# Performance work log

Hardware: AMD Instinct MI355X
Metric: run time of the kernel (lower is better)

The kernel has to match this reference:

```python
"""Two-layer hybrid decoder trunk (interleaved + parallel token mixers, adaLN conditioning).

Layer 0 (even): one combined input projection -> [pool channels | q | k | v | SiLU gate];
  mixer A = causal multi-scale pooling (windows 2/4/8/16 over 4 channel groups, pool - identity,
  per-group linear map, per-channel scale), mixer B = strictly causal stick-breaking attention
  (16 heads x 64, no softmax, no positional encoding, swept in 128-query blocks). Branch outputs are
  concatenated, multiplied by SiLU(gate) and sent through one output projection.
Layer 1 (odd): mixer C = short gated convolution y = B * conv3(C * h), times SiLU(gate), output projection.
Every layer: x <- x + (1 + g_c) * Mixer(RMSNorm(x) * (1 + s_c) + m_c), where (m_c, s_c, g_c) come from the
per-sequence conditioning vector c. Final RMSNorm.

Inputs: x (BATCH, SEQ, D_MODEL) float32, c (BATCH, D_MODEL) float32, plus parameters.
Output: (BATCH, SEQ, D_MODEL).
"""
import jax, jax.numpy as jnp
from jax import lax
import numpy as np

D_MODEL = 1024
BATCH = 8
SEQ = 4096
DEPTH = 2

EXPAND = 2
D_INNER = EXPAND * D_MODEL
D_POOL = D_INNER // 2
D_SB = D_INNER - D_POOL
POOL_WINDOWS = (2, 4, 8, 16)
N_POOL_GROUPS = len(POOL_WINDOWS)
POOL_GROUP = D_POOL // N_POOL_GROUPS
SB_HEAD_DIM = 64
SB_HEADS = D_SB // SB_HEAD_DIM
SB_BLOCK = 128
CONV_WIDTH = 3
D_CONV = D_INNER
D_IN_EVEN = D_POOL + 3 * D_SB + D_INNER
D_IN_ODD = 3 * D_CONV + D_INNER
N_EVEN = (DEPTH + 1) // 2
N_ODD = DEPTH // 2
EPS = 1e-6


def rmsnorm(x, g):
    xf = x.astype(jnp.float32)
    y = xf * lax.rsqrt(jnp.mean(xf * xf, axis=-1, keepdims=True) + EPS)
    return (y * g.astype(jnp.float32)).astype(x.dtype)


def adaln_params(c, w, b):
    m = jax.nn.silu(c) @ w + b
    shift, scale, gate = jnp.split(m, 3, axis=-1)
    return shift[:, None, :], scale[:, None, :], gate[:, None, :]


def pool_mixer(u, w_grp, scale):
    bsz, s, _ = u.shape
    uf = u.astype(jnp.float32)
    cs = jnp.cumsum(uf, axis=1)
    pos = jnp.arange(s, dtype=jnp.float32)
    outs = []
    for gi, w in enumerate(POOL_WINDOWS):
        sl = slice(gi * POOL_GROUP, (gi + 1) * POOL_GROUP)
        cg = cs[..., sl]
        prev = jnp.pad(cg, ((0, 0), (w, 0), (0, 0)))[:, :s]
        count = jnp.minimum(pos + 1.0, float(w))[None, :, None]
        outs.append((cg - prev) / count - uf[..., sl])
    p = jnp.stack(outs, axis=2).astype(u.dtype)
    y = jnp.einsum('bsgc,gcd->bsgd', p, w_grp).reshape(bsz, s, D_POOL)
    return y * scale


def stick_breaking_attention(q, k, v):
    bsz, s, _, _ = q.shape
    qh, kh, vh = (jnp.swapaxes(t, 1, 2) for t in (q, k, v))
    inv_sqrt = 1.0 / np.sqrt(SB_HEAD_DIM).astype(np.float32)
    outs = []
    for blk in range(s // SB_BLOCK):
        q0 = blk * SB_BLOCK
        end = q0 + SB_BLOCK
        qb = qh[:, :, q0:end]
        kb = kh[:, :, :end]
        vb = vh[:, :, :end]
        z = jnp.einsum('bhqd,bhkd->bhqk', qb, kb).astype(jnp.float32) * inv_sqrt
        q_pos = jnp.arange(q0, end)[:, None]
        k_pos = jnp.arange(end)[None, :]
        causal = k_pos < q_pos
        log_fail = jnp.where(causal, -jax.nn.softplus(z), 0.0)
        after = lax.cumsum(log_fail, axis=3, reverse=True) - log_fail
        a = jnp.where(causal, jnp.exp(jax.nn.log_sigmoid(z) + after), 0.0)
        outs.append(jnp.einsum('bhqk,bhkd->bhqd', a.astype(vb.dtype), vb))
    o = jnp.concatenate(outs, axis=2)
    return jnp.swapaxes(o, 1, 2).reshape(bsz, s, SB_HEADS * SB_HEAD_DIM)


def even_mixer(h, w_in, pool_w, pool_scale, w_out):
    bsz, s, _ = h.shape
    proj = h @ w_in
    u_pool, q, k, v, gate = jnp.split(
        proj, [D_POOL, D_POOL + D_SB, D_POOL + 2 * D_SB, D_POOL + 3 * D_SB], axis=-1)
    y_pool = pool_mixer(u_pool, pool_w, pool_scale)
    shp = (bsz, s, SB_HEADS, SB_HEAD_DIM)
    y_sb = stick_breaking_attention(q.reshape(shp), k.reshape(shp), v.reshape(shp))
    y = jnp.concatenate([y_pool, y_sb], axis=-1) * jax.nn.silu(gate)
    return y @ w_out


def odd_mixer(h, w_in, conv_w, conv_b, w_out):
    s = h.shape[1]
    proj = h @ w_in
    gb, gc, u, gate = jnp.split(proj, [D_CONV, 2 * D_CONV, 3 * D_CONV], axis=-1)
    u = gc * u
    up = jnp.pad(u, ((0, 0), (CONV_WIDTH - 1, 0), (0, 0)))
    conv = conv_b + sum(up[:, j:j + s] * conv_w[j] for j in range(CONV_WIDTH))
    y = gb * conv * jax.nn.silu(gate)
    return y @ w_out


def setup_inputs(seed: int = 0) -> dict:
    key = jax.random.key(seed)
    ks = jax.random.split(key, 16)
    f32 = jnp.float32
    D = D_MODEL
    nrm = lambda k, shp, sc: jax.random.normal(k, shp, f32) * sc
    return {
        "x": nrm(ks[0], (BATCH, SEQ, D), 1.0),
        "c": nrm(ks[1], (BATCH, D), 1.0),
        "norm_g": 1.0 + nrm(ks[2], (DEPTH, D), 0.02),
        "ada_w": nrm(ks[3], (DEPTH, D, 3 * D), 0.1 * D ** -0.5),
        "ada_b": nrm(ks[4], (DEPTH, 3 * D), 0.01),
        "even_w_in": nrm(ks[5], (N_EVEN, D, D_IN_EVEN), D ** -0.5),
        "pool_w": nrm(ks[6], (N_EVEN, N_POOL_GROUPS, POOL_GROUP, POOL_GROUP), POOL_GROUP ** -0.5),
        "pool_scale": 1.0 + nrm(ks[7], (N_EVEN, D_POOL), 0.02),
        "even_w_out": nrm(ks[8], (N_EVEN, D_INNER, D), D_INNER ** -0.5),
        "odd_w_in": nrm(ks[9], (N_ODD, D, D_IN_ODD), D ** -0.5),
        "conv_w": nrm(ks[10], (N_ODD, CONV_WIDTH, D_CONV), CONV_WIDTH ** -0.5),
        "conv_b": nrm(ks[11], (N_ODD, D_CONV), 0.01),
        "odd_w_out": nrm(ks[12], (N_ODD, D_INNER, D), D_INNER ** -0.5),
        "final_g": 1.0 + nrm(ks[13], (D,), 0.02),
    }


def reference(x, c, norm_g, ada_w, ada_b, even_w_in, pool_w, pool_scale, even_w_out,
              odd_w_in, conv_w, conv_b, odd_w_out, final_g):
    for i in range(DEPTH):
        shift, scale, gate = adaln_params(c, ada_w[i], ada_b[i])
        h = rmsnorm(x, norm_g[i]) * (1.0 + scale) + shift
        j = i // 2
        if i % 2 == 0:
            y = even_mixer(h, even_w_in[j], pool_w[j], pool_scale[j], even_w_out[j])
        else:
            y = odd_mixer(h, odd_w_in[j], conv_w[j], conv_b[j], odd_w_out[j])
        x = x + ((1.0 + gate) * y).astype(x.dtype)
    return rmsnorm(x, final_g)
```

## Files before the change

kernel.hip:

```cpp
#include <hip/hip_runtime.h>
#include <hip/hip_cooperative_groups.h>
#include <cstdio>
#include <cstdint>
namespace pg8 {
#define PG8_LAS __attribute__((address_space(3)))
typedef unsigned short bf16_t;
typedef short bf16x8 __attribute__((ext_vector_type(8)));
typedef float f32x4 __attribute__((ext_vector_type(4)));
typedef unsigned u32x4 __attribute__((ext_vector_type(4)));
constexpr int BM = 256, BK = 64, HALF = 128, HTB = HALF * BK * 2  , STAGE_BYTES = 8 * HTB, NXCD = 8, WGM = 8;

__host__ __device__ __forceinline__ int lds_byte(int r, int c) { const int st = (r >> 4) * 2 + (c >> 5), rr = r & 15, cc = c & 31, ob = rr * 64 + cc * 2; return st * 1024 + (ob ^ (((ob >> 9) & 1) << 5)); }
__host__ __device__ __forceinline__ void stage_rc(int b, int& R, int& C) { const int st = b / 1024, sb = b % 1024, swz = sb ^ (((sb >> 9) & 1) << 5); R = (st >> 1) * 16 + swz / 64; C = (st & 1) * 32 + (swz % 64) / 2; }
__host__ __device__ __forceinline__ int perm32(int rho) { const int n = rho >> 4, i = rho & 15; return 8 * (i >> 2) + 4 * n + (i & 3); }

struct Unit { int pm, pn; };
struct Gemm { const bf16_t* A; const bf16_t* Bt; int M, N, K; };

struct StaticOrder {
    int nM, nN, nwg, G, c;
    __host__ __device__ void init(int M, int N, int G_, int c_) { nM = M / BM; nN = N / BM; nwg = nM * nN; G = G_; c = c_; }
    __host__ __device__ bool next(int i, Unit& u) const {
        const long L = (long)i * G + c; if (L >= nwg) return false;
        int wgid = (int)L; { const int q = nwg / NXCD, r = nwg % NXCD, xcd = wgid % NXCD, off = wgid / NXCD; wgid = (xcd < r ? xcd * (q + 1) : r * (q + 1) + (xcd - r) * q) + off; }
// ... 186 lines not shown
        } else {
            XB_SPIN(xb_ld(&bar[XB_XGEN(b.x)]) == gen, bar);
            __builtin_amdgcn_fence(__ATOMIC_ACQUIRE, "agent");
            asm volatile("s_waitcnt vmcnt(0)" ::: "memory");
        }
    }
    __syncthreads();
}

namespace cg = cooperative_groups;
namespace mk {
using pg8::bf16_t; using pg8::bf16x8; using pg8::f32x4; using pg8::u32x4; using pg8::Unit; using pg8::Gemm;
typedef float f32x16 __attribute__((ext_vector_type(16)));
typedef float f32x2 __attribute__((ext_vector_type(2)));
typedef unsigned u32x2 __attribute__((ext_vector_type(2)));
typedef __bf16 bf16x2_t __attribute__((ext_vector_type(2)));

constexpr int D = 1024, NB = 8, S = 4096, M = NB * S, NT = 512;
constexpr float EPS = 1e-6f, LOG2E = 1.4426950408889634f, QSCALE = 0.125f * 1.4426950408889634f;
constexpr size_t MiB = 1ull << 20;
constexpr size_t WS_MOD = 0;
constexpr size_t WS_BAR = 200704;
constexpr size_t WS_W0A = 256 * 1024;
constexpr size_t WS_WV  = WS_W0A + 10 * MiB;
constexpr size_t WS_WO0 = WS_WV + 2 * MiB;
constexpr size_t WS_WP  = WS_WO0 + 4 * MiB;
constexpr size_t WS_W1  = WS_WP + MiB / 2;
constexpr size_t WS_WO1 = WS_W1 + 16 * MiB;
constexpr size_t WS_H   = WS_WO1 + 4 * MiB;
constexpr size_t WS_BIG = WS_H + 64 * MiB;
constexpr size_t WS_U = WS_BIG, WS_Q = WS_BIG + 64 * MiB, WS_K = WS_BIG + 128 * MiB, WS_VT = WS_BIG + 192 * MiB, WS_G = WS_BIG + 256 * MiB;
constexpr size_t WS_UP = WS_BIG, WS_G1 = WS_BIG + 128 * MiB;
constexpr size_t WS_END = WS_BIG + 384 * MiB;

struct Args { const float* in[14]; float* out; unsigned char* ws; int ph_lo, ph_hi; };

#define MK_DI __device__ __forceinline__
MK_DI unsigned pk(float lo, float hi) { f32x2 v = {lo, hi}; return __builtin_bit_cast(unsigned, __builtin_convertvector(v, bf16x2_t)); }
MK_DI float bflo(unsigned w) { return __uint_as_float(w << 16); }
MK_DI float bfhi(unsigned w) { return __uint_as_float(w & 0xffff0000u); }
MK_DI float silu_f(float v) { return v * __builtin_amdgcn_rcpf(1.0f + __builtin_amdgcn_exp2f(-v * LOG2E)); }
MK_DI void unpack8(const u32x4 w, float (&f)[8]) { f[0] = bflo(w.x); f[1] = bfhi(w.x); f[2] = bflo(w.y); f[3] = bfhi(w.y); f[4] = bflo(w.z); f[5] = bfhi(w.z); f[6] = bflo(w.w); f[7] = bfhi(w.w); }
MK_DI u32x4 pack8(const float (&f)[8]) { u32x4 w; w.x = pk(f[0], f[1]); w.y = pk(f[2], f[3]); w.z = pk(f[4], f[5]); w.w = pk(f[6], f[7]); return w; }

MK_DI void p0_adaln(const float* c, const float* ada_w, const float* ada_b, float* mod, float* sm) {
    const int tid = threadIdx.x;
    for (int blk = blockIdx.x; blk < 192; blk += gridDim.x) {
        for (int i = tid; i < 8192; i += NT) sm[i] = silu_f(c[i]);
        __syncthreads();
        const int col = tid & 31, ks = tid >> 5;
        const int gcn = blk * 32 + col, l = gcn / 3072, n = gcn % 3072;
        float acc[8];
#pragma unroll
        for (int b = 0; b < 8; ++b) acc[b] = 0.f;
        const float* w = ada_w + (size_t)l * 1024 * 3072 + n;
        for (int kk0 = 0; kk0 < 64; kk0 += 16) {
            float wv[16];
#pragma unroll
            for (int u = 0; u < 16; ++u) wv[u] = w[(size_t)(ks + 16 * (kk0 + u)) * 3072];
#pragma unroll
            for (int u = 0; u < 16; ++u) {
                const int k = ks + 16 * (kk0 + u);
#pragma unroll
                for (int b = 0; b < 8; ++b) acc[b] += sm[b * 1024 + k] * wv[u];
            }
        }
        float* red = sm + 8192;
#pragma unroll
        for (int b = 0; b < 8; ++b) red[(ks * 32 + col) * 8 + b] = acc[b];
        __syncthreads();
        if (tid < 256) {
            const int cc = tid & 31, b = tid >> 5; float s = 0.f;
            for (int k2 = 0; k2 < 16; ++k2) s += red[(k2 * 32 + cc) * 8 + b];
            const int g2 = blk * 32 + cc, l2 = g2 / 3072, n2 = g2 % 3072;
            mod[(l2 * 8 + b) * 3072 + n2] = s + ada_b[l2 * 3072 + n2];
        }
        __syncthreads();
    }
}

MK_DI void p0_transpose(const Args& a, float* sm) {
    const int tid = threadIdx.x;
    unsigned char* ws = a.ws;
    for (int t = blockIdx.x; t < 1168; t += gridDim.x) {
        const float* src; bf16_t* dst; int ld, K, tn, tk, mode;
        if (t < 320)       { src = a.in[5];  ld = 6144; K = 1024; tn = t >> 2; tk = t & 3; mode = 0; dst = (bf16_t*)(ws + WS_W0A); }
        else if (t < 384)  { const int u = t - 320; src = a.in[5] + 3072; ld = 6144; K = 1024; tn = u >> 2; tk = u & 3; mode = 1; dst = (bf16_t*)(ws + WS_WV); }
        else if (t < 512)  { const int u = t - 384; src = a.in[8];  ld = 1024; K = 2048; tn = u >> 3; tk = u & 7; mode = 1; dst = (bf16_t*)(ws + WS_WO0); }
        else if (t < 528)  { const int u = t - 512, g = u >> 2; src = a.in[6] + g * 65536; ld = 256; K = 256; tn = u & 3; tk = 0; mode = 1; dst = (bf16_t*)(ws + WS_WP) + g * 65536; }
        else if (t < 1040) { const int u = t - 528; src = a.in[9];  ld = 8192; K = 1024; tn = u >> 2; tk = u & 3; mode = 2; dst = (bf16_t*)(ws + WS_W1); }
        else               { const int u = t - 1040; src = a.in[12]; ld = 1024; K = 2048; tn = u >> 3; tk = u & 7; mode = 1; dst = (bf16_t*)(ws + WS_WO1); }
        const int nn = tid & 63, n1 = tn * 64 + nn, kr = tid >> 6;
        int col;
        if (mode == 0) col = n1 < 3072 ? n1 : n1 + 1024;
        else if (mode == 1) col = n1;
        else { const int pn = n1 >> 8, bj = (n1 >> 7) & 1, wc = (n1 >> 5) & 3, n = (n1 >> 4) & 1, fq = (n1 >> 2) & 3, j = n1 & 3; col = (2 * bj + n) * 2048 + 64 * pn + 16 * wc + 4 * fq + j; }
        const float* sp = src + (size_t)(tk * 256 + kr) * ld + col;
        float v[32];
#pragma unroll
        for (int e = 0; e < 32; ++e) v[e] = sp[(size_t)(8 * e) * ld];
#pragma unroll
        for (int e = 0; e < 32; ++e) sm[nn * 257 + kr + 8 * e] = v[e];
        __syncthreads();
#pragma unroll
        for (int i = 0; i < 4; ++i) {
            const int p = tid + 512 * i, wn = p & 63, kc = (p >> 6) * 8;
            float f[8];
#pragma unroll
            for (int j = 0; j < 8; ++j) f[j] = sm[wn * 257 + kc + j];
            *(u32x4*)(dst + (size_t)(tn * 64 + wn) * K + tk * 256 + kc) = pack8(f);
        }
        __syncthreads();
    }
}

MK_DI float wave_sum(float v) {
#pragma unroll
    for (int off = 32; off >= 1; off >>= 1) v += __shfl_xor(v, off);
    return v;
}
MK_DI void p_norm_mod(const float* xin, const float* g, const float* modl, bf16_t* H) {
    const int tid = threadIdx.x, lane = tid & 63, wid = tid >> 6, stride = gridDim.x * 8;
    for (int rowa = blockIdx.x * 8 + wid; rowa < M; rowa += 2 * stride) {
        const bool ok1 = rowa + stride < M;
        int rows[2]; rows[0] = rowa; rows[1] = ok1 ? rowa + stride : rowa;
        f32x4 v[2][4];
#pragma unroll
        for (int q = 0; q < 2; ++q)
#pragma unroll
            for (int j = 0; j < 4; ++j) v[q][j] = *(const f32x4*)(xin + (size_t)rows[q] * D + 4 * lane + 256 * j);
#pragma unroll
        for (int q = 0; q < 2; ++q) {
            float ss = 0.f;
#pragma unroll
            for (int j = 0; j < 4; ++j) ss += v[q][j].x * v[q][j].x + v[q][j].y * v[q][j].y + v[q][j].z * v[q][j].z + v[q][j].w * v[q][j].w;
            ss = wave_sum(ss);
            const float rstd = rsqrtf(ss * (1.0f / 1024.0f) + EPS);
            const float* mb = modl + (rows[q] >> 12) * 3072 + 4 * lane;
            if (q == 0 || ok1) {
#pragma unroll
                for (int j = 0; j < 4; ++j) {
                    const f32x4 gv = *(const f32x4*)(g + 4 * lane + 256 * j), sh = *(const f32x4*)(mb + 256 * j), sc = *(const f32x4*)(mb + 1024 + 256 * j);
                    const f32x4 hh = (v[q][j] * rstd) * gv * (sc + 1.0f) + sh;
                    u32x2 w; w.x = pk(hh.x, hh.y); w.y = pk(hh.z, hh.w);
                    *(u32x2*)(H + (size_t)rows[q] * D + 4 * lane + 256 * j) = w;
                }
            }
        }
    }
}
MK_DI void p_final_norm(float* xo, const float* g) {
    const int tid = threadIdx.x, lane = tid & 63, wid = tid >> 6, stride = gridDim.x * 8;
    for (int rowa = blockIdx.x * 8 + wid; rowa < M; rowa += 2 * stride) {
        const bool ok1 = rowa + stride < M;
        int rows[2]; rows[0] = rowa; rows[1] = ok1 ? rowa + stride : rowa;
        f32x4 v[2][4];
#pragma unroll
        for (int q = 0; q < 2; ++q)
#pragma unroll
            for (int j = 0; j < 4; ++j) v[q][j] = *(const f32x4*)(xo + (size_t)rows[q] * D + 4 * lane + 256 * j);
#pragma unroll
        for (int q = 0; q < 2; ++q) {
            float ss = 0.f;
#pragma unroll
            for (int j = 0; j < 4; ++j) ss += v[q][j].x * v[q][j].x + v[q][j].y * v[q][j].y + v[q][j].z * v[q][j].z + v[q][j].w * v[q][j].w;
            ss = wave_sum(ss);
            const float rstd = rsqrtf(ss * (1.0f / 1024.0f) + EPS);
            if (q == 0 || ok1) {
#pragma unroll
                for (int j = 0; j < 4; ++j) { const f32x4 gv = *(const f32x4*)(g + 4 * lane + 256 * j); *(f32x4*)(xo + (size_t)rows[q] * D + 4 * lane + 256 * j) = (v[q][j] * rstd) * gv; }
            }
        }
    }
}

struct EpiProj0 {
    static constexpr bool PERM = true, AFTER_DRAIN = false;
    bf16_t *U, *Q, *Kh, *G;
    MK_DI void operator()(const f32x4 (&acc)[2][2][4][2], const Unit& u, int wr, int wc, int fr, int fq) const {
        const int reg = u.pn >> 2, row0 = u.pm * 256 + wr * 64 + fr, cb = u.pn * 256 + wc * 32 + 8 * fq;
#pragma unroll
        for (int ai = 0; ai < 2; ++ai)
#pragma unroll
            for (int m = 0; m < 4; ++m) {
                const int row = row0 + ai * 128 + m * 16;
#pragma unroll
                for (int bj = 0; bj < 2; ++bj) {
                    const int c = cb + bj * 128; f32x4 v0 = acc[ai][bj][m][0], v1 = acc[ai][bj][m][1]; bf16_t* ptr;
                    if (reg == 0) ptr = U + (size_t)row * 1024 + c;
                    else if (reg == 1) { v0 *= QSCALE; v1 *= QSCALE; ptr = Q + (size_t)row * 1024 + (c - 1024); }
                    else if (reg == 2) { const int cc = c - 2048; ptr = Kh + ((size_t)((row >> 12) * 16 + (cc >> 6)) * 4096 + (row & 4095)) * 64 + (cc & 63); }
                    else { v0.x = silu_f(v0.x); v0.y = silu_f(v0.y); v0.z = silu_f(v0.z); v0.w = silu_f(v0.w); v1.x = silu_f(v1.x); v1.y = silu_f(v1.y); v1.z = silu_f(v1.z); v1.w = silu_f(v1.w);
                           ptr = G + (size_t)row * 2048 + (c - 3072); }
                    u32x4 w; w.x = pk(v0.x, v0.y); w.y = pk(v0.z, v0.w); w.z = pk(v1.x, v1.y); w.w = pk(v1.z, v1.w);
                    *(u32x4*)ptr = w;
                }
            }
    }
};
struct EpiVt {
    static constexpr bool PERM = true, AFTER_DRAIN = false;
    bf16_t* Vt;
    MK_DI void operator()(const f32x4 (&acc)[2][2][4][2], const Unit& u, int wr, int wc, int fr, int fq) const {
        const int row0 = u.pm * 256 + wr * 64 + fr, cb = u.pn * 256 + wc * 32 + 8 * fq;
#pragma unroll
        for (int ai = 0; ai < 2; ++ai)
// ... 1 lines not shown
            for (int m = 0; m < 4; ++m) {
                const int row = row0 + ai * 128 + m * 16;
#pragma unroll
                for (int bj = 0; bj < 2; ++bj) {
                    const f32x4 v0 = acc[ai][bj][m][0], v1 = acc[ai][bj][m][1];
                    u32x4 w; w.x = pk(v0.x, v0.y); w.y = pk(v0.z, v0.w); w.z = pk(v1.x, v1.y); w.w = pk(v1.z, v1.w);
                    *(u32x4*)(Vt + (size_t)row * 32768 + cb + bj * 128) = w;
                }
            }
    }
};
struct EpiRes {
    static constexpr bool PERM = false, AFTER_DRAIN = false;
    const float* res; float* out; const float* gate;
    MK_DI void operator()(const f32x4 (&acc)[2][2][4][2], const Unit& u, int wr, int wc, int fr, int fq) const {
        const int row0 = u.pm * 256 + wr * 64 + fr, col0 = u.pn * 256 + wc * 32 + 4 * fq, b = (u.pm * 256) >> 12;
        f32x4 gv[2][2];
#pragma unroll
        for (int bj = 0; bj < 2; ++bj)
#pragma unroll
            for (int n = 0; n < 2; ++n) gv[bj][n] = *(const f32x4*)(gate + b * 3072 + col0 + bj * 128 + n * 16) + 1.0f;
#pragma unroll
        for (int ai = 0; ai < 2; ++ai)
#pragma unroll
            for (int m = 0; m < 4; ++m) {
                const size_t off = (size_t)(row0 + ai * 128 + m * 16) * 1024 + col0;
#pragma unroll
                for (int bj = 0; bj < 2; ++bj)
#pragma unroll
                    for (int n = 0; n < 2; ++n) { const size_t o = off + bj * 128 + n * 16; const f32x4 r = *(const f32x4*)(res + o); *(f32x4*)(out + o) = r + gv[bj][n] * acc[ai][bj][m][n]; }
            }
    }
};
struct EpiGate {
    static constexpr bool PERM = false, AFTER_DRAIN = false;
    bf16_t *UP, *G1;
    MK_DI void operator()(const f32x4 (&acc)[2][2][4][2], const Unit& u, int wr, int wc, int fr, int fq) const {
        const int row0 = u.pm * 256 + wr * 64 + fr, ch0 = u.pn * 64 + wc * 16 + 4 * fq;
#pragma unroll
        for (int ai = 0; ai < 2; ++ai)
#pragma unroll
            for (int m = 0; m < 4; ++m) {
                const size_t off = (size_t)(row0 + ai * 128 + m * 16) * 2048 + ch0;
                const f32x4 gb = acc[ai][0][m][0], gc = acc[ai][0][m][1], uu = acc[ai][1][m][0], gt = acc[ai][1][m][1];
                const f32x4 up = gc * uu;
                f32x4 gg; gg.x = gb.x * silu_f(gt.x); gg.y = gb.y * silu_f(gt.y); gg.z = gb.z * silu_f(gt.z); gg.w = gb.w * silu_f(gt.w);
                u32x2 w0, w1; w0.x = pk(up.x, up.y); w0.y = pk(up.z, up.w); w1.x = pk(gg.x, gg.y); w1.y = pk(gg.z, gg.w);
                *(u32x2*)(UP + off) = w0; *(u32x2*)(G1 + off) = w1;
            }
    }
};
struct EpiGateConv {
    static constexpr bool PERM = false, AFTER_DRAIN = false;
    bf16_t* Y1; float* US; float* GS; const float* cw; const float* cbias;
    MK_DI void operator()(const f32x4 (&acc)[2][2][4][2], const Unit& u, int wr, int wc, int fr, int fq) const {
        const int lane = fq * 16 + fr, row0 = u.pm * 256 + wr * 64 + fr, ch0 = u.pn * 64 + wc * 16 + 4 * fq;
        const f32x4 w0 = *(const f32x4*)(cw + ch0), w1 = *(const f32x4*)(cw + 2048 + ch0), w2 = *(const f32x4*)(cw + 4096 + ch0), cb = *(const f32x4*)(cbias + ch0);
        const int src1 = (lane & 48) | ((fr + 15) & 15), src2 = (lane & 48) | ((fr + 14) & 15);
#pragma unroll
        for (int ai = 0; ai < 2; ++ai) {
            const int grp = u.pm * 4 + ai * 2 + wr;
            f32x4 p1 = {0.f, 0.f, 0.f, 0.f}, p2 = {0.f, 0.f, 0.f, 0.f};
#pragma unroll
            for (int m = 0; m < 4; ++m) {
                const f32x4 gb = acc[ai][0][m][0], gc = acc[ai][0][m][1], uu = acc[ai][1][m][0], gt = acc[ai][1][m][1];
                const f32x4 up = gc * uu;
                f32x4 gg; gg.x = gb.x * silu_f(gt.x); gg.y = gb.y * silu_f(gt.y); gg.z = gb.z * silu_f(gt.z); gg.w = gb.w * silu_f(gt.w);
                f32x4 r1, r2;
                r1.x = __shfl(up.x, src1); r1.y = __shfl(up.y, src1); r1.z = __shfl(up.z, src1); r1.w = __shfl(up.w, src1);
                r2.x = __shfl(up.x, src2); r2.y = __shfl(up.y, src2); r2.z = __shfl(up.z, src2); r2.w = __shfl(up.w, src2);
                f32x4 um1 = r1, um2 = r2;
                if (m > 0) { if (fr == 0) um1 = p1; if (fr < 2) um2 = p2; }
                p1 = r1; p2 = r2;
                const f32x4 y = gg * (cb + w0 * um2 + w1 * um1 + w2 * up);
                u32x2 w; w.x = pk(y.x, y.y); w.y = pk(y.z, y.w);
                *(u32x2*)(Y1 + (size_t)(row0 + ai * 128 + m * 16) * 2048 + ch0) = w;
                if (m == 0 && fr < 2) { *(f32x4*)(US + (size_t)(grp * 4 + fr) * 2048 + ch0) = up; *(f32x4*)(GS + (size_t)(grp * 2 + fr) * 2048 + ch0) = gg; }
                if (m == 3 && fr >= 14) *(f32x4*)(US + (size_t)(grp * 4 + fr - 12) * 2048 + ch0) = up;
            }
        }
    }
};
struct EpiPool {
    static constexpr bool PERM = true, AFTER_DRAIN = false;
    bf16_t* G; const float* pscale;
    MK_DI void operator()(const f32x4 (&acc)[2][2][4][2], const Unit& u, int wr, int wc, int fr, int fq) const {
        const int row0 = (u.pm & 127) * 256 + wr * 64 + fr, cb = u.pn * 256 + wc * 32 + 8 * fq;
        f32x4 ps[2][2];
#pragma unroll
        for (int bj = 0; bj < 2; ++bj) { ps[bj][0] = *(const f32x4*)(pscale + cb + bj * 128); ps[bj][1] = *(const f32x4*)(pscale + cb + bj * 128 + 4); }
#pragma unroll
        for (int ai = 0; ai < 2; ++ai)
#pragma unroll
            for (int m = 0; m < 4; ++m) {
                const int row = row0 + ai * 128 + m * 16;
#pragma unroll
                for (int bj = 0; bj < 2; ++bj) {
                    bf16_t* ptr = G + (size_t)row * 2048 + cb + bj * 128;
                    const u32x4 gw = *(const u32x4*)ptr;
                    const f32x4 v0 = acc[ai][bj][m][0] * ps[bj][0], v1 = acc[ai][bj][m][1] * ps[bj][1];
                    u32x4 w; w.x = pk(v0.x * bflo(gw.x), v0.y * bfhi(gw.x)); w.y = pk(v0.z * bflo(gw.y), v0.w * bfhi(gw.y));
                    w.z = pk(v1.x * bflo(gw.z), v1.y * bfhi(gw.z)); w.w = pk(v1.z * bflo(gw.w), v1.w * bfhi(gw.w));
                    *(u32x4*)ptr = w;
                }
            }
    }
};
struct PoolSched {
    int G, c;
    __device__ bool next(int i, Unit& u) const { const int L = i * G + c; if (L >= 512) return false; u.pm = L; u.pn = L >> 7; return true; }
    MK_DI void a_ready(const Unit&) const {}
    MK_DI void done(const Unit&) const {}
};

MK_DI void p_pool_prep(const bf16_t* U, bf16_t* P) {
    for (int item = blockIdx.x * NT + threadIdx.x; item < 1024 * 128; item += gridDim.x * NT) {
        const int chunk = item & 127, tb = item >> 7, g = chunk >> 5, w = 2 << g, t0 = tb * 32, pos0 = t0 & 4095;
        const bf16_t* up = U + (size_t)t0 * 1024 + chunk * 8;
        bf16_t* pp = P + ((size_t)g * 32768 + t0) * 256 + (chunk & 31) * 8;
        float s[8];
#pragma unroll
        for (int i = 0; i < 8; ++i) s[i] = 0.f;
        for (int i = 1; i < w; ++i) if (pos0 - i >= 0) { float f[8]; unpack8(*(const u32x4*)(up - (ptrdiff_t)i * 1024), f);
#pragma unroll
            for (int e = 0; e < 8; ++e) s[e] += f[e]; }
        for (int tt = 0; tt < 32; ++tt) {
            float cur[8], p[8]; unpack8(*(const u32x4*)(up + (size_t)tt * 1024), cur);
            const int cnt = (pos0 + tt + 1) < w ? (pos0 + tt + 1) : w; const float inv = 1.0f / (float)cnt;
#pragma unroll
            for (int e = 0; e < 8; ++e) { s[e] += cur[e]; p[e] = s[e] * inv - cur[e]; }
            *(u32x4*)(pp + (size_t)tt * 256) = pack8(p);
            const int old = tt - (w - 1);
            if (pos0 + old >= 0) { float f[8]; unpack8(*(const u32x4*)(up + (ptrdiff_t)old * 1024), f);
#pragma unroll
                for (int e = 0; e < 8; ++e) s[e] -= f[e]; }
        }
    }
}

#define MK_MFMA32(a, b, c) __builtin_amdgcn_mfma_f32_32x32x16_bf16((a), (b), (c), 0, 0, 0)
MK_DI void p_attn(const bf16_t* Q, const bf16_t* Kh, const bf16_t* Vt, bf16_t* G) {
    const int tid = threadIdx.x, lane = tid & 63, wid = tid >> 6, r = lane & 31, h = lane >> 5;
    const int pr = (r & 0x13) | ((r & 4) << 1) | ((r & 8) >> 1);
    for (int unit = blockIdx.x * 8 + wid; unit < 16384; unit += gridDim.x * 8) {
        const int qb = unit & 127, head = (unit >> 7) & 15, b = unit >> 11, q0 = qb * 32;
        const bf16_t* qp = Q + (size_t)(b * 4096 + q0 + r) * 1024 + head * 64 + 8 * h;
        bf16x8 qf[4];
#pragma unroll
        for (int kk = 0; kk < 4; ++kk) qf[kk] = *(const bf16x8*)(qp + 16 * kk);
        const bf16_t* kbase = Kh + ((size_t)(b * 16 + head) * 4096 + pr) * 64 + 8 * h;
        const bf16_t* vbase = Vt + (size_t)(head * 64 + r) * 32768 + b * 4096 + 8 * h;
        f32x16 o0, o1;
#pragma unroll
        for (int i = 0; i < 16; ++i) { o0[i] = 0.f; o1[i] = 0.f; }
        float carry = 1.0f;
        bf16x8 kf[4], vf[4], kf1[4], vf1[4];
#pragma unroll
        for (int kk = 0; kk < 4; ++kk) kf[kk] = *(const bf16x8*)(kbase + (size_t)q0 * 64 + 16 * kk);
#pragma unroll
        for (int i = 0; i < 4; ++i) vf[i] = *(const bf16x8*)(vbase + (size_t)(i >> 1) * 32 * 32768 + q0 + 16 * (i & 1));
        { const int kl1 = q0 >= 32 ? q0 - 32 : 0;
#pragma unroll
          for (int kk = 0; kk < 4; ++kk) kf1[kk] = *(const bf16x8*)(kbase + (size_t)kl1 * 64 + 16 * kk);
#pragma unroll
          for (int i = 0; i < 4; ++i) vf1[i] = *(const bf16x8*)(vbase + (size_t)(i >> 1) * 32 * 32768 + kl1 + 16 * (i & 1)); }
        int k0 = q0;
        for (;;) {
            const int k1 = k0 - 32, k2 = k0 - 64, kl = k2 < 0 ? 0 : k2;
            bf16x8 kn[4], vn[4];
#pragma unroll
            for (int kk = 0; kk < 4; ++kk) kn[kk] = *(const bf16x8*)(kbase + (size_t)kl * 64 + 16 * kk);
#pragma unroll
            for (int i = 0; i < 4; ++i) vn[i] = *(const bf16x8*)(vbase + (size_t)(i >> 1) * 32 * 32768 + kl + 16 * (i & 1));
            f32x16 z;
#pragma unroll
// ... 73 lines not shown
        const f32x4 w0 = *(const f32x4*)(cw + c4), w1 = *(const f32x4*)(cw + 2048 + c4), w2 = *(const f32x4*)(cw + 4096 + c4), cb = *(const f32x4*)(cbias + c4);
        const f32x4 y = gg * (cb + w0 * um2 + w1 * um1 + w2 * cur);
        u32x2 w; w.x = pk(y.x, y.y); w.y = pk(y.z, y.w);
        *(u32x2*)(Y1 + (size_t)(grp * 64 + i) * 2048 + c4) = w;
    }
}

template <class Epi> MK_DI void run_gemm(PG8_LAS unsigned char* lds, const bf16_t* A, const bf16_t* Bt, int Mr, int Nc, int K, const Epi& E) {
    Gemm g; g.A = A; g.Bt = Bt; g.M = Mr; g.N = Nc; g.K = K;
    pg8::StaticOrder so; so.init(Mr, Nc, (int)gridDim.x, (int)blockIdx.x);
    pg8::gemm_phase<Epi, pg8::StaticOrder, true, true>(lds, g, so, E);
}

__global__ void __launch_bounds__(512, 2) mk_fwd(Args a) {
    extern __shared__ __attribute__((aligned(16))) unsigned char smem[];
    cg::grid_group grid = cg::this_grid();
    PG8_LAS unsigned char* lds = (PG8_LAS unsigned char*)smem;
    float* smf = (float*)smem;
    unsigned char* ws = a.ws;
    const int lo = a.ph_lo, hi = a.ph_hi;
    float* mod = (float*)(ws + WS_MOD);
    bf16_t* H = (bf16_t*)(ws + WS_H);
    bf16_t *U = (bf16_t*)(ws + WS_U), *Q = (bf16_t*)(ws + WS_Q), *Kh = (bf16_t*)(ws + WS_K), *Vt = (bf16_t*)(ws + WS_VT), *G = (bf16_t*)(ws + WS_G);
    bf16_t *UP = (bf16_t*)(ws + WS_UP), *G1 = (bf16_t*)(ws + WS_G1);
#define MK_IN(k) (lo <= (k) && (k) < hi)
    volatile LAS unsigned* xst = (volatile LAS unsigned*)(lds + 131072);
    if (threadIdx.x < 4) xst[threadIdx.x] = 0u;
    __syncthreads();
    XcdBarrier xbar = xcd_barrier_post((unsigned*)(ws + WS_BAR), xst);
    if (lo < 0) grid.sync();
#define MK_SEAM(k) do { if (MK_IN(k) && MK_IN((k) + 1)) xcd_barrier(xbar); } while (0)
    if (MK_IN(0)) { p0_adaln(a.in[1], a.in[3], a.in[4], mod, smf); p0_transpose(a, smf); }
    MK_SEAM(0);
    if (MK_IN(1)) p_norm_mod(a.in[0], a.in[2], mod, H);
    MK_SEAM(1);
    if (MK_IN(2)) {
        EpiProj0 e0; e0.U = U; e0.Q = Q; e0.Kh = Kh; e0.G = G;
        run_gemm(lds, H, (const bf16_t*)(ws + WS_W0A), M, 5120, 1024, e0);
        EpiVt e1; e1.Vt = Vt;
        run_gemm(lds, (const bf16_t*)(ws + WS_WV), H, 1024, M, 1024, e1);
    }
    MK_SEAM(2);
    if (MK_IN(3)) { p_attn(Q, Kh, Vt, G); p_pool_prep(U, H); }
    MK_SEAM(3);
    if (MK_IN(4)) {
        EpiPool e; e.G = G; e.pscale = a.in[7];
        Gemm g; g.A = H; g.Bt = (const bf16_t*)(ws + WS_WP); g.M = 4 * M; g.N = 1024; g.K = 256;
        PoolSched ps; ps.G = (int)gridDim.x; ps.c = (int)blockIdx.x;
        pg8::gemm_phase<EpiPool, PoolSched, true, true>(lds, g, ps, e);
    }
    MK_SEAM(4);
    if (MK_IN(5)) { EpiRes e; e.res = a.in[0]; e.out = a.out; e.gate = mod + 2048; run_gemm(lds, G, (const bf16_t*)(ws + WS_WO0), M, 1024, 2048, e); }
    MK_SEAM(5);
    if (MK_IN(6)) p_norm_mod(a.out, a.in[2] + 1024, mod + 8 * 3072, H);
    MK_SEAM(6);
    float* US = (float*)(ws + WS_UP); float* GS = (float*)(ws + WS_UP + 16 * MiB);
    if (MK_IN(7)) { EpiGateConv e; e.Y1 = G1; e.US = US; e.GS = GS; e.cw = a.in[10]; e.cbias = a.in[11]; run_gemm(lds, H, (const bf16_t*)(ws + WS_W1), M, 8192, 1024, e); }
    MK_SEAM(7);
    if (MK_IN(8)) p_fixup(US, GS, a.in[10], a.in[11], G1);
    MK_SEAM(8);
    if (MK_IN(9)) { EpiRes e; e.res = a.out; e.out = a.out; e.gate = mod + 8 * 3072 + 2048; run_gemm(lds, G1, (const bf16_t*)(ws + WS_WO1), M, 1024, 2048, e); }
    MK_SEAM(9);
    if (MK_IN(10)) p_final_norm(a.out, a.in[13]);
}
}

#ifndef MK_ONE_LAUNCH
#define MK_ONE_LAUNCH 1
#endif
constexpr int MK_LDS_BYTES = 131072 + 16;
extern "C" void kernel_launch(void* const* d_in, const int* in_sizes, int n_in, void* d_out, int out_size, void* d_ws, size_t ws_size, hipStream_t stream) {
    static int grid = 0;
    if (grid == 0) {
        if (n_in != 14 || out_size != mk::M * mk::D || ws_size < mk::WS_END) { fprintf(stderr, "kernel_launch: unexpected shapes (n_in %d, out %d, ws %zu < %zu)\n", n_in, out_size, ws_size, (size_t)mk::WS_END); grid = -1; return; }
        int dev = 0, cus = 0, per_cu = 0;
        if (hipGetDevice(&dev) != hipSuccess || hipDeviceGetAttribute(&cus, hipDeviceAttributeMultiprocessorCount, dev) != hipSuccess) { grid = -1; return; }
        if (hipFuncSetAttribute((const void*)mk::mk_fwd, hipFuncAttributeMaxDynamicSharedMemorySize, MK_LDS_BYTES) != hipSuccess) { fprintf(stderr, "kernel_launch: hipFuncSetAttribute failed\n"); grid = -1; return; }
        if (hipOccupancyMaxActiveBlocksPerMultiprocessor(&per_cu, (const void*)mk::mk_fwd, 512, MK_LDS_BYTES) != hipSuccess || per_cu < 1) { per_cu = 1; (void)hipGetLastError(); }
        grid = cus;
    }
    if (grid < 0) return;
    if (hipMemsetAsync((char*)d_ws + mk::WS_BAR, 0, XCD_BAR_WORDS * sizeof(unsigned), stream) != hipSuccess) { fprintf(stderr, "kernel_launch: memset of barrier words failed\n"); return; }
    mk::Args a{};
    for (int i = 0; i < 14; ++i) a.in[i] = (const float*)d_in[i];
    a.out = (float*)d_out; a.ws = (unsigned char*)d_ws;
#if MK_ONE_LAUNCH
    a.ph_lo = 0; a.ph_hi = 11;
    void* args[] = {&a};
    hipError_t e = hipLaunchCooperativeKernel((const void*)mk::mk_fwd, dim3(grid), dim3(512), args, MK_LDS_BYTES, stream);
    if (e != hipSuccess) fprintf(stderr, "kernel_launch: cooperative launch failed: %s (grid %d)\n", hipGetErrorString(e), grid);
#else
    for (int ph = 0; ph < 11; ++ph) { a.ph_lo = ph; a.ph_hi = ph + 1; hipLaunchKernelGGL(mk::mk_fwd, dim3(grid), dim3(512), MK_LDS_BYTES, stream, a); }
#endif
}
```

Baseline: 1.549 ms.

## Fold pool linear map into input projection and fuse layer-1 RMSNorm into epilogues

The per-group pool linear map is folded into the even-layer input projection weights with a small GEMM during setup, so the separate pool GEMM phase disappears. Pooling then runs directly on the projected channels and multiplies in pool scale and gate in one pass. The layer-1 RMSNorm/adaLN is moved into epilogues: the residual GEMM epilogue writes the unnormalized, gain-scaled activations plus per-row partial sums of squares. The next GEMM epilogue applies rsqrt and a precomputed shift-times-weight term, which removes a full normalization pass and two grid barriers. It relies on the linearity of pooling and projection and adds new workspace buffers, with some precision risk from folding weights in bf16.

```diff
diff --git a/kernel.hip b/kernel.hip
--- a/kernel.hip
+++ b/kernel.hip
@@ -242,11 +242,18 @@
 constexpr size_t WS_U = WS_BIG, WS_Q = WS_BIG + 64 * MiB, WS_K = WS_BIG + 128 * MiB, WS_VT = WS_BIG + 192 * MiB, WS_G = WS_BIG + 256 * MiB;
 constexpr size_t WS_UP = WS_BIG, WS_G1 = WS_BIG + 128 * MiB;
 constexpr size_t WS_END = WS_BIG + 384 * MiB;
+constexpr size_t WS_STATS = WS_END;
+constexpr size_t WS_GS = WS_STATS + 512 * 1024;
+constexpr size_t WS_SHW = WS_GS + 32 * 1024;
+constexpr size_t WS_WINP = WS_SHW + 256 * 1024;
+constexpr size_t WS_END2 = WS_WINP + 2 * MiB;
 
 struct Args { const float* in[14]; float* out; unsigned char* ws; int ph_lo, ph_hi; };
 
 #define MK_DI __device__ __forceinline__
 MK_DI unsigned pk(float lo, float hi) { f32x2 v = {lo, hi}; return __builtin_bit_cast(unsigned, __builtin_convertvector(v, bf16x2_t)); }
+MK_DI int lane_id() { return (int)__builtin_amdgcn_mbcnt_hi(~0u, __builtin_amdgcn_mbcnt_lo(~0u, 0u)); }
+MK_DI int wave_id() { return __builtin_amdgcn_readfirstlane((int)(threadIdx.x >> 6)); }
 MK_DI float bflo(unsigned w) { return __uint_as_float(w << 16); }
 MK_DI float bfhi(unsigned w) { return __uint_as_float(w & 0xffff0000u); }
 MK_DI float silu_f(float v) { return v * __builtin_amdgcn_rcpf(1.0f + __builtin_amdgcn_exp2f(-v * LOG2E)); }
@@ -292,14 +299,21 @@
 MK_DI void p0_transpose(const Args& a, float* sm) {
     const int tid = threadIdx.x;
     unsigned char* ws = a.ws;
-    for (int t = blockIdx.x; t < 1168; t += gridDim.x) {
+    for (int i = blockIdx.x * NT + tid; i < 131072; i += gridDim.x * NT) {
+        const int c8 = i & 31, k = (i >> 5) & 1023, g = i >> 15;
+        const float* sp = a.in[5] + (size_t)k * 6144 + g * 256 + c8 * 8;
+        const f32x4 v0 = *(const f32x4*)sp, v1 = *(const f32x4*)(sp + 4);
+        u32x4 w; w.x = pk(v0.x, v0.y); w.y = pk(v0.z, v0.w); w.z = pk(v1.x, v1.y); w.w = pk(v1.z, v1.w);
+        *(u32x4*)((bf16_t*)(ws + WS_WINP) + ((size_t)g * 1024 + k) * 256 + c8 * 8) = w;
+    }
+    for (int t = blockIdx.x; t < 1104; t += gridDim.x) {
         const float* src; bf16_t* dst; int ld, K, tn, tk, mode;
-        if (t < 320)       { src = a.in[5];  ld = 6144; K = 1024; tn = t >> 2; tk = t & 3; mode = 0; dst = (bf16_t*)(ws + WS_W0A); }
-        else if (t < 384)  { const int u = t - 320; src = a.in[5] + 3072; ld = 6144; K = 1024; tn = u >> 2; tk = u & 3; mode = 1; dst = (bf16_t*)(ws + WS_WV); }
-        else if (t < 512)  { const int u = t - 384; src = a.in[8];  ld = 1024; K = 2048; tn = u >> 3; tk = u & 7; mode = 1; dst = (bf16_t*)(ws + WS_WO0); }
-        else if (t < 528)  { const int u = t - 512, g = u >> 2; src = a.in[6] + g * 65536; ld = 256; K = 256; tn = u & 3; tk = 0; mode = 1; dst = (bf16_t*)(ws + WS_WP) + g * 65536; }
-        else if (t < 1040) { const int u = t - 528; src = a.in[9];  ld = 8192; K = 1024; tn = u >> 2; tk = u & 3; mode = 2; dst = (bf16_t*)(ws + WS_W1); }
-        else               { const int u = t - 1040; src = a.in[12]; ld = 1024; K = 2048; tn = u >> 3; tk = u & 7; mode = 1; dst = (bf16_t*)(ws + WS_WO1); }
+        if (t < 256)       { src = a.in[5];  ld = 6144; K = 1024; tn = 16 + (t >> 2); tk = t & 3; mode = 0; dst = (bf16_t*)(ws + WS_W0A); }
+        else if (t < 320)  { const int u = t - 256; src = a.in[5] + 3072; ld = 6144; K = 1024; tn = u >> 2; tk = u & 3; mode = 1; dst = (bf16_t*)(ws + WS_WV); }
+        else if (t < 448)  { const int u = t - 320; src = a.in[8];  ld = 1024; K = 2048; tn = u >> 3; tk = u & 7; mode = 1; dst = (bf16_t*)(ws + WS_WO0); }
+        else if (t < 464)  { const int u = t - 448, g = u >> 2; src = a.in[6] + g * 65536; ld = 256; K = 256; tn = u & 3; tk = 0; mode = 1; dst = (bf16_t*)(ws + WS_WP) + g * 65536; }
+        else if (t < 976)  { const int u = t - 464; src = a.in[9];  ld = 8192; K = 1024; tn = u >> 2; tk = u & 3; mode = 2; dst = (bf16_t*)(ws + WS_W1); }
+        else               { const int u = t - 976; src = a.in[12]; ld = 1024; K = 2048; tn = u >> 3; tk = u & 7; mode = 1; dst = (bf16_t*)(ws + WS_WO1); }
         const int nn = tid & 63, n1 = tn * 64 + nn, kr = tid >> 6;
         int col;
         if (mode == 0) col = n1 < 3072 ? n1 : n1 + 1024;
@@ -330,7 +344,7 @@
     return v;
 }
 MK_DI void p_norm_mod(const float* xin, const float* g, const float* modl, bf16_t* H) {
-    const int tid = threadIdx.x, lane = tid & 63, wid = tid >> 6, stride = gridDim.x * 8;
+    const int tid = threadIdx.x, lane = lane_id(), wid = wave_id(), stride = gridDim.x * 8;
     for (int rowa = blockIdx.x * 8 + wid; rowa < M; rowa += 2 * stride) {
         const bool ok1 = rowa + stride < M;
         int rows[2]; rows[0] = rowa; rows[1] = ok1 ? rowa + stride : rowa;
@@ -360,7 +374,7 @@
     }
 }
 MK_DI void p_final_norm(float* xo, const float* g) {
-    const int tid = threadIdx.x, lane = tid & 63, wid = tid >> 6, stride = gridDim.x * 8;
+    const int tid = threadIdx.x, lane = lane_id(), wid = wave_id(), stride = gridDim.x * 8;
     for (int rowa = blockIdx.x * 8 + wid; rowa < M; rowa += 2 * stride) {
         const bool ok1 = rowa + stride < M;
         int rows[2]; rows[0] = rowa; rows[1] = ok1 ? rowa + stride : rowa;
@@ -382,6 +396,35 @@
             }
         }
     }
+}
+
+MK_DI void p1_side(const float* g1, const float* mod1, const bf16_t* Wt1, float* gs, float* stats, float* shW, float* sm) {
+    const int tid = threadIdx.x, lane = lane_id(), wid = wave_id();
+    if (blockIdx.x == 0) for (int i = tid; i < 8192; i += NT) gs[i] = g1[i & 1023] * (1.0f + mod1[(i >> 10) * 3072 + 1024 + (i & 1023)]);
+    for (int i = tid; i < 8192; i += NT) sm[i] = mod1[(i >> 10) * 3072 + (i & 1023)];
+    __syncthreads();
+    for (int n = blockIdx.x * 8 + wid; n < 8192; n += gridDim.x * 8) {
+        float w[16];
+        { float f[8]; unpack8(*(const u32x4*)(Wt1 + (size_t)n * 1024 + lane * 16), f);
+#pragma unroll
+          for (int j = 0; j < 8; ++j) w[j] = f[j];
+          unpack8(*(const u32x4*)(Wt1 + (size_t)n * 1024 + lane * 16 + 8), f);
+#pragma unroll
+          for (int j = 0; j < 8; ++j) w[8 + j] = f[j]; }
+        float sb[8];
+#pragma unroll
+        for (int b = 0; b < 8; ++b) {
+            float s = 0.f;
+#pragma unroll
+            for (int j4 = 0; j4 < 4; ++j4) { const f32x4 sv = *(const f32x4*)(sm + b * 1024 + lane * 16 + 4 * j4); s += sv.x * w[4 * j4] + sv.y * w[4 * j4 + 1] + sv.z * w[4 * j4 + 2] + sv.w * w[4 * j4 + 3]; }
+            sb[b] = wave_sum(s);
+        }
+        if (lane == 0) {
+#pragma unroll
+            for (int b = 0; b < 8; ++b) shW[b * 8192 + n] = sb[b];
+        }
+    }
+    __syncthreads();
 }
 
 struct EpiProj0 {
@@ -449,6 +492,37 @@
             }
     }
 };
+struct EpiResNorm {
+    static constexpr bool PERM = false, AFTER_DRAIN = false;
+    const float* res; float* out; const float* gate; const float* gs; bf16_t* Hn; float* stats; float* sred;
+    MK_DI void operator()(const f32x4 (&acc)[2][2][4][2], const Unit& u, int wr, int wc, int fr, int fq) const {
+        const int row0 = u.pm * 256 + wr * 64 + fr, col0 = u.pn * 256 + wc * 32 + 4 * fq, b = (u.pm * 256) >> 12;
+        f32x4 gv[2][2], gsv[2][2];
+#pragma unroll
+        for (int bj = 0; bj < 2; ++bj)
+#pragma unroll
+            for (int n = 0; n < 2; ++n) { gv[bj][n] = *(const f32x4*)(gate + b * 3072 + col0 + bj * 128 + n * 16) + 1.0f; gsv[bj][n] = *(const f32x4*)(gs + b * 1024 + col0 + bj * 128 + n * 16); }
+#pragma unroll
+        for (int ai = 0; ai < 2; ++ai)
+#pragma unroll
+            for (int m = 0; m < 4; ++m) {
+                const int row = row0 + ai * 128 + m * 16; const size_t off = (size_t)row * 1024 + col0;
+                float ssq = 0.f;
+#pragma unroll
+                for (int bj = 0; bj < 2; ++bj)
+#pragma unroll
+                    for (int n = 0; n < 2; ++n) {
+                        const size_t o = off + bj * 128 + n * 16; const f32x4 r = *(const f32x4*)(res + o); const f32x4 x1 = r + gv[bj][n] * acc[ai][bj][m][n];
+                        *(f32x4*)(out + o) = x1; ssq += x1.x * x1.x + x1.y * x1.y + x1.z * x1.z + x1.w * x1.w;
+                        const f32x4 hv = x1 * gsv[bj][n]; u32x2 w; w.x = pk(hv.x, hv.y); w.y = pk(hv.z, hv.w); *(u32x2*)(Hn + o) = w;
+                    }
+                ssq += __shfl_xor(ssq, 16); ssq += __shfl_xor(ssq, 32);
+                if (fq == 0) sred[(ai * 128 + wr * 64 + m * 16 + fr) * 4 + wc] = ssq;
+            }
+        __syncthreads();
+        if (threadIdx.x < 256) { const f32x4 p = *(const f32x4*)(sred + threadIdx.x * 4); stats[(size_t)(u.pm * 256 + threadIdx.x) * 4 + u.pn] = (p.x + p.y) + (p.z + p.w); }
+    }
+};
 struct EpiGate {
     static constexpr bool PERM = false, AFTER_DRAIN = false;
     bf16_t *UP, *G1;
@@ -469,9 +543,16 @@
 };
 struct EpiGateConv {
     static constexpr bool PERM = false, AFTER_DRAIN = false;
-    bf16_t* Y1; float* US; float* GS; const float* cw; const float* cbias;
+    bf16_t* Y1; float* US; float* GS; const float* cw; const float* cbias; const float* stats; const float* shW;
     MK_DI void operator()(const f32x4 (&acc)[2][2][4][2], const Unit& u, int wr, int wc, int fr, int fq) const {
         const int lane = fq * 16 + fr, row0 = u.pm * 256 + wr * 64 + fr, ch0 = u.pn * 64 + wc * 16 + 4 * fq;
+        const float* sp = shW + ((u.pm * 256) >> 12) * 8192 + u.pn * 256 + wc * 32 + 4 * fq;
+        const f32x4 s00 = *(const f32x4*)(sp), s01 = *(const f32x4*)(sp + 16), s10 = *(const f32x4*)(sp + 128), s11 = *(const f32x4*)(sp + 144);
+        float rsv[2][4];
+#pragma unroll
+        for (int ai = 0; ai < 2; ++ai)
+#pragma unroll
+            for (int m = 0; m < 4; ++m) { const f32x4 p = *(const f32x4*)(stats + (size_t)(row0 + ai * 128 + m * 16) * 4); rsv[ai][m] = (p.x + p.y) + (p.z + p.w); }
         const f32x4 w0 = *(const f32x4*)(cw + ch0), w1 = *(const f32x4*)(cw + 2048 + ch0), w2 = *(const f32x4*)(cw + 4096 + ch0), cb = *(const f32x4*)(cbias + ch0);
         const int src1 = (lane & 48) | ((fr + 15) & 15), src2 = (lane & 48) | ((fr + 14) & 15);
 #pragma unroll
@@ -480,7 +561,8 @@
             f32x4 p1 = {0.f, 0.f, 0.f, 0.f}, p2 = {0.f, 0.f, 0.f, 0.f};
 #pragma unroll
             for (int m = 0; m < 4; ++m) {
-                const f32x4 gb = acc[ai][0][m][0], gc = acc[ai][0][m][1], uu = acc[ai][1][m][0], gt = acc[ai][1][m][1];
+                const float rs = rsqrtf(rsv[ai][m] * (1.0f / 1024.0f) + EPS);
+                const f32x4 gb = acc[ai][0][m][0] * rs + s00, gc = acc[ai][0][m][1] * rs + s01, uu = acc[ai][1][m][0] * rs + s10, gt = acc[ai][1][m][1] * rs + s11;
                 const f32x4 up = gc * uu;
                 f32x4 gg; gg.x = gb.x * silu_f(gt.x); gg.y = gb.y * silu_f(gt.y); gg.z = gb.z * silu_f(gt.z); gg.w = gb.w * silu_f(gt.w);
                 f32x4 r1, r2;
@@ -498,14 +580,11 @@
         }
     }
 };
-struct EpiPool {
+struct EpiFold {
     static constexpr bool PERM = true, AFTER_DRAIN = false;
-    bf16_t* G; const float* pscale;
+    bf16_t* W;
     MK_DI void operator()(const f32x4 (&acc)[2][2][4][2], const Unit& u, int wr, int wc, int fr, int fq) const {
-        const int row0 = (u.pm & 127) * 256 + wr * 64 + fr, cb = u.pn * 256 + wc * 32 + 8 * fq;
-        f32x4 ps[2][2];
-#pragma unroll
-        for (int bj = 0; bj < 2; ++bj) { ps[bj][0] = *(const f32x4*)(pscale + cb + bj * 128); ps[bj][1] = *(const f32x4*)(pscale + cb + bj * 128 + 4); }
+        const int row0 = u.pm * 256 + wr * 64 + fr, cb = (u.pn & 3) * 256 + wc * 32 + 8 * fq;
 #pragma unroll
         for (int ai = 0; ai < 2; ++ai)
 #pragma unroll
@@ -513,40 +592,37 @@
                 const int row = row0 + ai * 128 + m * 16;
 #pragma unroll
                 for (int bj = 0; bj < 2; ++bj) {
-                    bf16_t* ptr = G + (size_t)row * 2048 + cb + bj * 128;
-                    const u32x4 gw = *(const u32x4*)ptr;
-                    const f32x4 v0 = acc[ai][bj][m][0] * ps[bj][0], v1 = acc[ai][bj][m][1] * ps[bj][1];
-                    u32x4 w; w.x = pk(v0.x * bflo(gw.x), v0.y * bfhi(gw.x)); w.y = pk(v0.z * bflo(gw.y), v0.w * bfhi(gw.y));
-                    w.z = pk(v1.x * bflo(gw.z), v1.y * bfhi(gw.z)); w.w = pk(v1.z * bflo(gw.w), v1.w * bfhi(gw.w));
-                    *(u32x4*)ptr = w;
+                    const f32x4 v0 = acc[ai][bj][m][0], v1 = acc[ai][bj][m][1];
+                    u32x4 w; w.x = pk(v0.x, v0.y); w.y = pk(v0.z, v0.w); w.z = pk(v1.x, v1.y); w.w = pk(v1.z, v1.w);
+                    *(u32x4*)(W + (size_t)row * 1024 + cb + bj * 128) = w;
                 }
             }
     }
 };
-struct PoolSched {
+struct FoldSched {
     int G, c;
-    __device__ bool next(int i, Unit& u) const { const int L = i * G + c; if (L >= 512) return false; u.pm = L; u.pn = L >> 7; return true; }
+    __device__ bool next(int i, Unit& u) const { const int L = i * G + c; if (L >= 16) return false; u.pm = L >> 2; u.pn = L; return true; }
     MK_DI void a_ready(const Unit&) const {}
     MK_DI void done(const Unit&) const {}
 };
 
-MK_DI void p_pool_prep(const bf16_t* U, bf16_t* P) {
+MK_DI void p_pool_finish(const bf16_t* U, bf16_t* G, const float* pscale) {
     for (int item = blockIdx.x * NT + threadIdx.x; item < 1024 * 128; item += gridDim.x * NT) {
         const int chunk = item & 127, tb = item >> 7, g = chunk >> 5, w = 2 << g, t0 = tb * 32, pos0 = t0 & 4095;
         const bf16_t* up = U + (size_t)t0 * 1024 + chunk * 8;
-        bf16_t* pp = P + ((size_t)g * 32768 + t0) * 256 + (chunk & 31) * 8;
-        float s[8];
-#pragma unroll
-        for (int i = 0; i < 8; ++i) s[i] = 0.f;
+        bf16_t* gp = G + (size_t)t0 * 2048 + chunk * 8;
+        float s[8], ps[8];
+#pragma unroll
+        for (int i = 0; i < 8; ++i) { s[i] = 0.f; ps[i] = pscale[chunk * 8 + i]; }
         for (int i = 1; i < w; ++i) if (pos0 - i >= 0) { float f[8]; unpack8(*(const u32x4*)(up - (ptrdiff_t)i * 1024), f);
 #pragma unroll
             for (int e = 0; e < 8; ++e) s[e] += f[e]; }
         for (int tt = 0; tt < 32; ++tt) {
-            float cur[8], p[8]; unpack8(*(const u32x4*)(up + (size_t)tt * 1024), cur);
+            float cur[8], gg[8], p[8]; unpack8(*(const u32x4*)(up + (size_t)tt * 1024), cur); unpack8(*(const u32x4*)(gp + (size_t)tt * 2048), gg);
             const int cnt = (pos0 + tt + 1) < w ? (pos0 + tt + 1) : w; const float inv = 1.0f / (float)cnt;
 #pragma unroll
-            for (int e = 0; e < 8; ++e) { s[e] += cur[e]; p[e] = s[e] * inv - cur[e]; }
-            *(u32x4*)(pp + (size_t)tt * 256) = pack8(p);
+            for (int e = 0; e < 8; ++e) { s[e] += cur[e]; p[e] = (s[e] * inv - cur[e]) * ps[e] * gg[e]; }
+            *(u32x4*)(gp + (size_t)tt * 2048) = pack8(p);
             const int old = tt - (w - 1);
             if (pos0 + old >= 0) { float f[8]; unpack8(*(const u32x4*)(up + (ptrdiff_t)old * 1024), f);
 #pragma unroll
@@ -557,7 +633,7 @@
 
 #define MK_MFMA32(a, b, c) __builtin_amdgcn_mfma_f32_32x32x16_bf16((a), (b), (c), 0, 0, 0)
 MK_DI void p_attn(const bf16_t* Q, const bf16_t* Kh, const bf16_t* Vt, bf16_t* G) {
-    const int tid = threadIdx.x, lane = tid & 63, wid = tid >> 6, r = lane & 31, h = lane >> 5;
+    const int tid = threadIdx.x, lane = lane_id(), wid = wave_id(), r = lane & 31, h = lane >> 5;
     const int pr = (r & 0x13) | ((r & 4) << 1) | ((r & 8) >> 1);
     for (int unit = blockIdx.x * 8 + wid; unit < 16384; unit += gridDim.x * 8) {
         const int qb = unit & 127, head = (unit >> 7) & 15, b = unit >> 11, q0 = qb * 32;
@@ -697,7 +773,14 @@
 #define MK_SEAM(k) do { if (MK_IN(k) && MK_IN((k) + 1)) xcd_barrier(xbar); } while (0)
     if (MK_IN(0)) { p0_adaln(a.in[1], a.in[3], a.in[4], mod, smf); p0_transpose(a, smf); }
     MK_SEAM(0);
-    if (MK_IN(1)) p_norm_mod(a.in[0], a.in[2], mod, H);
+    float* stats = (float*)(ws + WS_STATS); float* gs = (float*)(ws + WS_GS); float* shW = (float*)(ws + WS_SHW);
+    if (MK_IN(1)) { p1_side(a.in[2] + 1024, mod + 8 * 3072, (const bf16_t*)(ws + WS_W1), gs, stats, shW, smf); p_norm_mod(a.in[0], a.in[2], mod, H); }
+    if (MK_IN(1) && blockIdx.x < 16) {
+        EpiFold e; e.W = (bf16_t*)(ws + WS_W0A);
+        Gemm g; g.A = (const bf16_t*)(ws + WS_WP); g.Bt = (const bf16_t*)(ws + WS_WINP); g.M = 1024; g.N = 4096; int kf = 256; asm volatile("" : "+s"(kf)); g.K = kf;
+        FoldSched fs; fs.G = (int)gridDim.x; fs.c = (int)blockIdx.x;
+        pg8::gemm_phase<EpiFold, FoldSched, true, true>(lds, g, fs, e);
+    }
     MK_SEAM(1);
     if (MK_IN(2)) {
         EpiProj0 e0; e0.U = U; e0.Q = Q; e0.Kh = Kh; e0.G = G;
@@ -706,21 +789,12 @@
         run_gemm(lds, (const bf16_t*)(ws + WS_WV), H, 1024, M, 1024, e1);
     }
     MK_SEAM(2);
-    if (MK_IN(3)) { p_attn(Q, Kh, Vt, G); p_pool_prep(U, H); }
+    if (MK_IN(3)) { p_attn(Q, Kh, Vt, G); p_pool_finish(U, G, a.in[7]); }
     MK_SEAM(3);
-    if (MK_IN(4)) {
-        EpiPool e; e.G = G; e.pscale = a.in[7];
-        Gemm g; g.A = H; g.Bt = (const bf16_t*)(ws + WS_WP); g.M = 4 * M; g.N = 1024; g.K = 256;
-        PoolSched ps; ps.G = (int)gridDim.x; ps.c = (int)blockIdx.x;
-        pg8::gemm_phase<EpiPool, PoolSched, true, true>(lds, g, ps, e);
-    }
-    MK_SEAM(4);
-    if (MK_IN(5)) { EpiRes e; e.res = a.in[0]; e.out = a.out; e.gate = mod + 2048; run_gemm(lds, G, (const bf16_t*)(ws + WS_WO0), M, 1024, 2048, e); }
+    if (MK_IN(5)) { EpiResNorm e; e.res = a.in[0]; e.out = a.out; e.gate = mod + 2048; e.gs = gs; e.Hn = H; e.stats = stats; e.sred = (float*)(smem + 131072 + 16); run_gemm(lds, G, (const bf16_t*)(ws + WS_WO0), M, 1024, 2048, e); }
     MK_SEAM(5);
-    if (MK_IN(6)) p_norm_mod(a.out, a.in[2] + 1024, mod + 8 * 3072, H);
-    MK_SEAM(6);
     float* US = (float*)(ws + WS_UP); float* GS = (float*)(ws + WS_UP + 16 * MiB);
-    if (MK_IN(7)) { EpiGateConv e; e.Y1 = G1; e.US = US; e.GS = GS; e.cw = a.in[10]; e.cbias = a.in[11]; run_gemm(lds, H, (const bf16_t*)(ws + WS_W1), M, 8192, 1024, e); }
+    if (MK_IN(7)) { EpiGateConv e; e.Y1 = G1; e.US = US; e.GS = GS; e.cw = a.in[10]; e.cbias = a.in[11]; e.stats = stats; e.shW = shW; run_gemm(lds, H, (const bf16_t*)(ws + WS_W1), M, 8192, 1024, e); }
     MK_SEAM(7);
     if (MK_IN(8)) p_fixup(US, GS, a.in[10], a.in[11], G1);
     MK_SEAM(8);
@@ -733,11 +807,11 @@
 #ifndef MK_ONE_LAUNCH
 #define MK_ONE_LAUNCH 1
 #endif
-constexpr int MK_LDS_BYTES = 131072 + 16;
+constexpr int MK_LDS_BYTES = 131072 + 16 + 4096;
 extern "C" void kernel_launch(void* const* d_in, const int* in_sizes, int n_in, void* d_out, int out_size, void* d_ws, size_t ws_size, hipStream_t stream) {
     static int grid = 0;
     if (grid == 0) {
-        if (n_in != 14 || out_size != mk::M * mk::D || ws_size < mk::WS_END) { fprintf(stderr, "kernel_launch: unexpected shapes (n_in %d, out %d, ws %zu < %zu)\n", n_in, out_size, ws_size, (size_t)mk::WS_END); grid = -1; return; }
+        if (n_in != 14 || out_size != mk::M * mk::D || ws_size < mk::WS_END2) { fprintf(stderr, "kernel_launch: unexpected shapes (n_in %d, out %d, ws %zu < %zu)\n", n_in, out_size, ws_size, (size_t)mk::WS_END2); grid = -1; return; }
         int dev = 0, cus = 0, per_cu = 0;
         if (hipGetDevice(&dev) != hipSuccess || hipDeviceGetAttribute(&cus, hipDeviceAttributeMultiprocessorCount, dev) != hipSuccess) { grid = -1; return; }
         if (hipFuncSetAttribute((const void*)mk::mk_fwd, hipFuncAttributeMaxDynamicSharedMemorySize, MK_LDS_BYTES) != hipSuccess) { fprintf(stderr, "kernel_launch: hipFuncSetAttribute failed\n"); grid = -1; return; }
```

Result: faster. 1.518 ms (-2.0%).
